# Performance work log

Hardware: AMD Instinct MI355X
Metric: run time of the kernel (lower is better)

## Reference

```python
"""One layer of a conditioned hybrid bidirectional encoder trunk with parallel head groups, applied to two request groups that share the same weights.

Layer (Conformer macaron with adaLN conditioning):
  x += 1/2 * g1 * SwiGLU_1(mod(rmsnorm(x), sh1, sc1))
  x += g2 * W_out[ SWA-GQA-with-sink heads || MLA heads ](mod(rmsnorm(x), sh2, sc2))
  x += 1/2 * g3 * SwiGLU_2(mod(rmsnorm(x), sh3, sc3))
  x  = rmsnorm(x)
where (sh*, sc*, g*) = Linear(silu(c)) per sequence.

Inputs:  x_prompt (BATCH, SEQ, D_MODEL), x_sample (DEC_BATCH, DEC_SEQ, D_MODEL),
         c_prompt (BATCH, D_MODEL), c_sample (DEC_BATCH, D_MODEL), weights stacked over DEPTH.
Outputs: (y_prompt (BATCH, SEQ, D_MODEL), y_sample (DEC_BATCH, DEC_SEQ, D_MODEL)).
"""
import math
import jax, jax.numpy as jnp
from jax import lax
import numpy as np

D_MODEL = 1024
BATCH = 4
SEQ = 8192
DEPTH = 1
DEC_BATCH = 8
DEC_SEQ = 4096

D_FF = 2816
N_HEADS_A = 8
N_KV_A = 2
HEAD_DIM_A = 64
GROUP_A = N_HEADS_A // N_KV_A
WINDOW = 128
BLOCK = 128
N_HEADS_B = 8
Q_LORA = 256
KV_LORA = 128
NOPE_B = 64
ROPE_B = 32
QK_DIM_B = NOPE_B + ROPE_B
V_DIM_B = 64
ROPE_THETA = 10000.0
EPS = 1e-6
A_Q = N_HEADS_A * HEAD_DIM_A
A_KV = N_KV_A * HEAD_DIM_A
IN_WIDTH = A_Q + 2 * A_KV + Q_LORA + KV_LORA + ROPE_B
MIX_WIDTH = N_HEADS_A * HEAD_DIM_A + N_HEADS_B * V_DIM_B
N_MOD = 9


def rmsnorm(x, g):
    xf = x.astype(jnp.float32)
    y = xf * lax.rsqrt(jnp.mean(xf * xf, axis=-1, keepdims=True) + EPS)
    return (y * g.astype(jnp.float32)).astype(x.dtype)


def modulate(h, shift, scale):
    return h * (1 + scale[:, None, :]) + shift[:, None, :]


def rope(x):
    S, d = x.shape[1], x.shape[-1]
    pos = jnp.arange(S, dtype=jnp.float32)
    inv = ROPE_THETA ** (-jnp.arange(0, d, 2, dtype=jnp.float32) / d)
    ang = pos[:, None] * inv[None, :]
    cos = jnp.cos(ang)[None, :, None, :]
    sin = jnp.sin(ang)[None, :, None, :]
    xf = x.astype(jnp.float32)
    x1, x2 = xf[..., : d // 2], xf[..., d // 2:]
    out = jnp.concatenate([x1 * cos - x2 * sin, x2 * cos + x1 * sin], axis=-1)
    return out.astype(x.dtype)


def swiglu(h, wg, wu, wd):
    return (jax.nn.silu(h @ wg) * (h @ wu)) @ wd


def window_attention(q, k, v, sink):
    B, S, H, d = q.shape
    nb = S // BLOCK
    qb = q.reshape(B, nb, BLOCK, N_KV_A, GROUP_A, d)
    pad = ((0, 0), (BLOCK, BLOCK), (0, 0), (0, 0))
    kp = jnp.pad(k, pad).reshape(B, nb + 2, BLOCK, N_KV_A, d)
    vp = jnp.pad(v, pad).reshape(B, nb + 2, BLOCK, N_KV_A, d)
    kw = jnp.concatenate([kp[:, :-2], kp[:, 1:-1], kp[:, 2:]], axis=2)
    vw = jnp.concatenate([vp[:, :-2], vp[:, 1:-1], vp[:, 2:]], axis=2)
    s = jnp.einsum('bnqhgd,bnjhd->bnhgqj', qb, kw).astype(jnp.float32) / math.sqrt(d)
    qi = jnp.arange(BLOCK)[:, None]
    kj = jnp.arange(3 * BLOCK)[None, :]
    band = jnp.abs(kj - BLOCK - qi) <= WINDOW
    kpos = jnp.arange(nb)[:, None] * BLOCK + jnp.arange(3 * BLOCK)[None, :] - BLOCK
    inside = (kpos >= 0) & (kpos < S)
    mask = band[None, :, :] & inside[:, None, :]
    s = jnp.where(mask[None, :, None, None, :, :], s, -1e30)
    sk = sink.astype(jnp.float32).reshape(N_KV_A, GROUP_A)[None, None, :, :, None, None]
    m = jnp.maximum(jnp.max(s, axis=-1, keepdims=True), sk)
    p = jnp.exp(s - m)
    p = p / (jnp.sum(p, axis=-1, keepdims=True) + jnp.exp(sk - m))
    o = jnp.einsum('bnhgqj,bnjhd->bnqhgd', p.astype(v.dtype), vw)
    return o.reshape(B, S, H * d)


def dense_attention(q, k, v):
    B, S, H, dq = q.shape
    nb = S // BLOCK
    qb = q.reshape(B, nb, BLOCK, H, dq).transpose(1, 0, 2, 3, 4)
    scale = 1.0 / math.sqrt(dq)

    def one(qblk):
        s = jnp.einsum('bqhd,bkhd->bhqk', qblk, k).astype(jnp.float32) * scale
        p = jax.nn.softmax(s, axis=-1)
        return jnp.einsum('bhqk,bkhd->bqhd', p.astype(v.dtype), v)

    o = lax.map(one, qb)
    return o.transpose(1, 0, 2, 3, 4).reshape(B, S, H * v.shape[-1])


def token_mixing(h, w_in, swa_q_norm, swa_k_norm, swa_sink, mla_q_lora_norm, mla_w_uq,
                 mla_kv_lora_norm, mla_w_ukv, mla_q_norm, mla_k_norm, w_out):
    B, S, _ = h.shape
    z = h @ w_in
    cuts = np.cumsum([A_Q, A_KV, A_KV, Q_LORA, KV_LORA]).tolist()
    qa, ka, va, cq, ckv, kr = jnp.split(z, cuts, axis=-1)
    qa = rope(rmsnorm(qa.reshape(B, S, N_HEADS_A, HEAD_DIM_A), swa_q_norm))
    ka = rope(rmsnorm(ka.reshape(B, S, N_KV_A, HEAD_DIM_A), swa_k_norm))
    va = va.reshape(B, S, N_KV_A, HEAD_DIM_A)
    oa = window_attention(qa, ka, va, swa_sink)
    qb = (rmsnorm(cq, mla_q_lora_norm) @ mla_w_uq).reshape(B, S, N_HEADS_B, QK_DIM_B)
    kv = (rmsnorm(ckv, mla_kv_lora_norm) @ mla_w_ukv).reshape(B, S, N_HEADS_B, NOPE_B + V_DIM_B)
    k_nope, vb = kv[..., :NOPE_B], kv[..., NOPE_B:]
    k_rope = jnp.broadcast_to(kr[:, :, None, :], (B, S, N_HEADS_B, ROPE_B))
    kb = jnp.concatenate([k_nope, k_rope], axis=-1)
    qb = rmsnorm(qb, mla_q_norm)
    kb = rmsnorm(kb, mla_k_norm)
    qb = jnp.concatenate([qb[..., :NOPE_B], rope(qb[..., NOPE_B:])], axis=-1)
    kb = jnp.concatenate([kb[..., :NOPE_B], rope(kb[..., NOPE_B:])], axis=-1)
    ob = dense_attention(qb, kb, vb)
    return jnp.concatenate([oa, ob], axis=-1) @ w_out


def setup_inputs(seed: int = 0) -> dict:
    key = jax.random.key(seed)
    ks = jax.random.split(key, 32)
    f32 = jnp.float32

    def nrm(k, shape, std):
        return jax.random.normal(k, shape, f32) * std

    def gain(k, dim):
        return 1.0 + 0.02 * jax.random.normal(k, (DEPTH, dim), f32)

    L = DEPTH
    return {
        "x_prompt": nrm(ks[0], (BATCH, SEQ, D_MODEL), 1.0),
        "x_sample": nrm(ks[1], (DEC_BATCH, DEC_SEQ, D_MODEL), 1.0),
        "c_prompt": nrm(ks[2], (BATCH, D_MODEL), 1.0),
        "c_sample": nrm(ks[3], (DEC_BATCH, D_MODEL), 1.0),
        "ada_w": nrm(ks[4], (L, D_MODEL, N_MOD * D_MODEL), D_MODEL ** -0.5),
        "ada_b": nrm(ks[5], (L, N_MOD * D_MODEL), 0.02),
        "ffn1_norm": gain(ks[6], D_MODEL),
        "ffn1_wg": nrm(ks[7], (L, D_MODEL, D_FF), D_MODEL ** -0.5),
        "ffn1_wu": nrm(ks[8], (L, D_MODEL, D_FF), D_MODEL ** -0.5),
        "ffn1_wd": nrm(ks[9], (L, D_FF, D_MODEL), D_FF ** -0.5),
        "mix_norm": gain(ks[10], D_MODEL),
        "w_in": nrm(ks[11], (L, D_MODEL, IN_WIDTH), D_MODEL ** -0.5),
        "swa_q_norm": gain(ks[12], HEAD_DIM_A),
        "swa_k_norm": gain(ks[13], HEAD_DIM_A),
        "swa_sink": nrm(ks[14], (L, N_HEADS_A), 0.5),
        "mla_q_lora_norm": gain(ks[15], Q_LORA),
        "mla_w_uq": nrm(ks[16], (L, Q_LORA, N_HEADS_B * QK_DIM_B), Q_LORA ** -0.5),
        "mla_kv_lora_norm": gain(ks[17], KV_LORA),
        "mla_w_ukv": nrm(ks[18], (L, KV_LORA, N_HEADS_B * (NOPE_B + V_DIM_B)), KV_LORA ** -0.5),
        "mla_q_norm": gain(ks[19], QK_DIM_B),
        "mla_k_norm": gain(ks[20], QK_DIM_B),
        "w_out": nrm(ks[21], (L, MIX_WIDTH, D_MODEL), MIX_WIDTH ** -0.5),
        "ffn2_norm": gain(ks[22], D_MODEL),
        "ffn2_wg": nrm(ks[23], (L, D_MODEL, D_FF), D_MODEL ** -0.5),
        "ffn2_wu": nrm(ks[24], (L, D_MODEL, D_FF), D_MODEL ** -0.5),
        "ffn2_wd": nrm(ks[25], (L, D_FF, D_MODEL), D_FF ** -0.5),
        "final_norm": gain(ks[26], D_MODEL),
    }


def reference(x_prompt, x_sample, c_prompt, c_sample, ada_w, ada_b, ffn1_norm, ffn1_wg, ffn1_wu,
              ffn1_wd, mix_norm, w_in, swa_q_norm, swa_k_norm, swa_sink, mla_q_lora_norm, mla_w_uq,
              mla_kv_lora_norm, mla_w_ukv, mla_q_norm, mla_k_norm, w_out, ffn2_norm, ffn2_wg,
              ffn2_wu, ffn2_wd, final_norm):
    def trunk(x, c):
        for l in range(DEPTH):
            mod = jax.nn.silu(c) @ ada_w[l] + ada_b[l]
            sh1, sc1, g1, sh2, sc2, g2, sh3, sc3, g3 = jnp.split(mod, N_MOD, axis=-1)
            h = modulate(rmsnorm(x, ffn1_norm[l]), sh1, sc1)
            x = x + 0.5 * g1[:, None, :] * swiglu(h, ffn1_wg[l], ffn1_wu[l], ffn1_wd[l])
            h = modulate(rmsnorm(x, mix_norm[l]), sh2, sc2)
            y = token_mixing(h, w_in[l], swa_q_norm[l], swa_k_norm[l], swa_sink[l],
                             mla_q_lora_norm[l], mla_w_uq[l], mla_kv_lora_norm[l], mla_w_ukv[l],
                             mla_q_norm[l], mla_k_norm[l], w_out[l])
            x = x + g2[:, None, :] * y
            h = modulate(rmsnorm(x, ffn2_norm[l]), sh3, sc3)
            x = x + 0.5 * g3[:, None, :] * swiglu(h, ffn2_wg[l], ffn2_wu[l], ffn2_wd[l])
            x = rmsnorm(x, final_norm[l])
        return x

    y_prompt = trunk(x_prompt, c_prompt)
    y_sample = trunk(x_sample, c_sample)
    return (y_prompt, y_sample)
```

## Files before the change

### kernel.hip

```cpp
#include <hip/hip_runtime.h>
#include <hip/hip_cooperative_groups.h>
#include <cstdio>
#include <cstdint>
namespace cg = cooperative_groups;
namespace pg8 {
#define PG8_LAS __attribute__((address_space(3)))
typedef unsigned short bf16_t;
typedef short bf16x8 __attribute__((ext_vector_type(8)));
typedef float f32x4 __attribute__((ext_vector_type(4)));
typedef unsigned u32x4 __attribute__((ext_vector_type(4)));
constexpr int BM = 256, BK = 64, HALF = 128, HTB = HALF * BK * 2  , STAGE_BYTES = 8 * HTB, NXCD = 8, WGM = 8;

__host__ __device__ __forceinline__ int lds_byte(int r, int c) { const int st = (r >> 4) * 2 + (c >> 5), rr = r & 15, cc = c & 31, ob = rr * 64 + cc * 2; return st * 1024 + (ob ^ (((ob >> 9) & 1) << 5)); }
__host__ __device__ __forceinline__ void stage_rc(int b, int& R, int& C) { const int st = b / 1024, sb = b % 1024, swz = sb ^ (((sb >> 9) & 1) << 5); R = (st >> 1) * 16 + swz / 64; C = (st & 1) * 32 + (swz % 64) / 2; }
__host__ __device__ __forceinline__ int perm32(int rho) { const int n = rho >> 4, i = rho & 15; return 8 * (i >> 2) + 4 * n + (i & 3); }
struct Unit { int pm, pn; };
struct Gemm { const bf16_t* A; const bf16_t* Bt; int M, N, K, lda; };

struct StaticOrder {
    int nM, nN, nwg, G, c;
    __host__ __device__ void init(int M, int N, int G_, int c_) { nM = M / BM; nN = N / BM; nwg = nM * nN; G = G_; c = c_; }
    __host__ __device__ bool next(int i, Unit& u) const {
        const long L = (long)i * G + c; if (L >= nwg) return false;
        int wgid = (int)L; { const int q = nwg / NXCD, r = nwg % NXCD, xcd = wgid % NXCD, off = wgid / NXCD; wgid = (xcd < r ? xcd * (q + 1) : r * (q + 1) + (xcd - r) * q) + off; }
// ... 244 lines not shown

struct Args { const float* in[27]; float* out; unsigned char* ws; };

__device__ __forceinline__ void transpose_item(const float* W, int K, int N, bf16_t* WT, int mode, LAS float* scr, int item, int lane) {
    const int nblk = N / 32, kb = item / nblk, nb = item % nblk, k0 = 64 * kb, n0 = 32 * nb;
    int d0 = n0;
    if (mode == 1) d0 = (n0 >> 7) * 256 + (n0 & 127);
    else if (mode == 2) d0 = (n0 >> 7) * 256 + 128 + (n0 & 127);
#pragma unroll 8
    for (int i = 0; i < 32; ++i) { const int kk = 2 * i + (lane >> 5); scr[kk * 33 + (lane & 31)] = W[(size_t)(k0 + kk) * N + n0 + (lane & 31)]; }
    asm volatile("s_waitcnt lgkmcnt(0)" ::: "memory");
    const int c = lane & 7;
#pragma unroll
    for (int j = 0; j < 4; ++j) { const int n = (lane >> 3) + 8 * j; const LAS float* s = scr + (8 * c) * 33 + n;
        u32x4 o; o.x = pk2(s[0 * 33], s[1 * 33]); o.y = pk2(s[2 * 33], s[3 * 33]); o.z = pk2(s[4 * 33], s[5 * 33]); o.w = pk2(s[6 * 33], s[7 * 33]);
        *(u32x4*)(WT + (size_t)(d0 + n) * K + k0 + 8 * c) = o; }
    asm volatile("s_waitcnt lgkmcnt(0)" ::: "memory");
}

typedef const Args __attribute__((address_space(4)))* KArgs0;
__device__ __forceinline__ void phase0(KArgs0 ap, LAS unsigned char* lds, int tid, int wave, int lane) {
    unsigned char* ws = ap->ws;
    {
        LAS float* scr = (LAS float*)(lds + wave * 8704);
        const int gw = blockIdx.x * NWAVES + wave, NGW = gridDim.x * NWAVES;
        constexpr int I_G = (D / 64) * (FF / 32), I_D = (FF / 64) * (D / 32), I_IN = (D / 64) * (INW / 32), I_UQ = (256 / 64) * (768 / 32), I_UKV = (128 / 64) * (1024 / 32), I_OUT = (D / 64) * (D / 32);
        constexpr int NITEMS = 4 * I_G + 2 * I_D + I_IN + I_UQ + I_UKV + I_OUT;
        for (int it = gw; it < NITEMS; it += NGW) {
            int r = it;
            if (r < I_G) { transpose_item(ap->in[7], D, FF, (bf16_t*)(ws + WS_WGU1), 1, scr, r, lane); continue; } r -= I_G;
            if (r < I_G) { transpose_item(ap->in[8], D, FF, (bf16_t*)(ws + WS_WGU1), 2, scr, r, lane); continue; } r -= I_G;
            if (r < I_D) { transpose_item(ap->in[9], FF, D, (bf16_t*)(ws + WS_WD1), 0, scr, r, lane); continue; } r -= I_D;
            if (r < I_G) { transpose_item(ap->in[23], D, FF, (bf16_t*)(ws + WS_WGU2), 1, scr, r, lane); continue; } r -= I_G;
            if (r < I_G) { transpose_item(ap->in[24], D, FF, (bf16_t*)(ws + WS_WGU2), 2, scr, r, lane); continue; } r -= I_G;
            if (r < I_D) { transpose_item(ap->in[25], FF, D, (bf16_t*)(ws + WS_WD2), 0, scr, r, lane); continue; } r -= I_D;
            if (r < I_IN) { transpose_item(ap->in[11], D, INW, (bf16_t*)(ws + WS_WIN), 0, scr, r, lane); continue; } r -= I_IN;
            if (r < I_UQ) { transpose_item(ap->in[16], 256, 768, (bf16_t*)(ws + WS_WUQ), 0, scr, r, lane); continue; } r -= I_UQ;
            if (r < I_UKV) { transpose_item(ap->in[18], 256, 1024, (bf16_t*)(ws + WS_WUKV), 0, scr, r, lane); continue; } r -= I_UKV;
            transpose_item(ap->in[21], D, D, (bf16_t*)(ws + WS_WOUT), 0, scr, r, lane);
        }
        { for (int i = blockIdx.x * NT + tid; i < 1024 * 16; i += gridDim.x * NT) *(u32x4*)(ws + WS_WUKV + (size_t)(i >> 4) * 512 + 256 + (i & 15) * 16) = (u32x4){0u, 0u, 0u, 0u}; }
        { u32x4* p = (u32x4*)(ws + WS_WIN + (size_t)INW * D * 2); const int n16 = (ZW - INW) * D * 2 / 16;
          for (int i = blockIdx.x * NT + tid; i < n16; i += gridDim.x * NT) p[i] = (u32x4){0u, 0u, 0u, 0u}; }
    }
    __syncthreads();
    {
        LAS float* sc = (LAS float*)lds;
        float* mod = (float*)(ws + WS_MOD);
        const float* adaw = ap->in[4]; const float* adab = ap->in[5];
        for (int item = blockIdx.x; item < 18 * 16; item += gridDim.x) {
            const int cb = item % 18, kc = item / 18;
            __syncthreads();
            for (int i = tid; i < 12 * 64; i += NT) { const int s = i >> 6, kk = i & 63;
                const float c = (s < 4) ? ap->in[2][s * D + kc * 64 + kk] : ap->in[3][(s - 4) * D + kc * 64 + kk];
                sc[i] = c / (1.0f + __expf(-c)); }
            __syncthreads();
            const int col = cb * 512 + tid;
            float acc[12];
#pragma unroll
            for (int s = 0; s < 12; ++s) acc[s] = 0.f;
            const float* wp = adaw + (size_t)(kc * 64) * MODW + col;
#pragma unroll 8
            for (int kk = 0; kk < 64; ++kk) { const float w = wp[(size_t)kk * MODW];
#pragma unroll
                for (int s = 0; s < 12; ++s) acc[s] += sc[s * 64 + kk] * w; }
            const float b = (kc == 0) ? adab[col] : 0.f;
#pragma unroll
            for (int s = 0; s < 12; ++s) atomicAdd(mod + s * MODW + col, acc[s] + b);
        }
    }
}

__device__ __forceinline__ void load_row16(const float* x, int lane, float (&v)[16]) {
#pragma unroll
    for (int j = 0; j < 2; ++j) { const f32x4 a = *(const f32x4*)(x + 512 * j + 8 * lane), b = *(const f32x4*)(x + 512 * j + 8 * lane + 4);
        v[8 * j + 0] = a.x; v[8 * j + 1] = a.y; v[8 * j + 2] = a.z; v[8 * j + 3] = a.w; v[8 * j + 4] = b.x; v[8 * j + 5] = b.y; v[8 * j + 6] = b.z; v[8 * j + 7] = b.w; }
}
__device__ __forceinline__ void load_row16(const bf16_t* x, int lane, float (&v)[16]) {
#pragma unroll
    for (int j = 0; j < 2; ++j) { const u32x4 w = *(const u32x4*)(x + 512 * j + 8 * lane);
        v[8 * j + 0] = bflo(w.x); v[8 * j + 1] = bfhi(w.x); v[8 * j + 2] = bflo(w.y); v[8 * j + 3] = bfhi(w.y); v[8 * j + 4] = bflo(w.z); v[8 * j + 5] = bfhi(w.z); v[8 * j + 6] = bflo(w.w); v[8 * j + 7] = bfhi(w.w); }
}
template <class XT>
__device__ __forceinline__ void norm_mod_phase(const XT* x, const float* gain, const float* mod  , int shoff, int seq_shift, bf16_t* H, int wave, int lane) {
    const int gw = blockIdx.x * NWAVES + wave, NGW = gridDim.x * NWAVES;
    float gv[16]; load_row16(gain, lane, gv);
    for (int m = gw; m < GM; m += NGW) {
        float v[16]; load_row16(x + (size_t)m * D, lane, v);
        const float* mp = mod + (size_t)(m >> seq_shift) * MODW + shoff;
        float sh[16], sc[16]; load_row16(mp, lane, sh); load_row16(mp + D, lane, sc);
        float s = 0.f;
#pragma unroll
        for (int e = 0; e < 16; ++e) s += v[e] * v[e];
        const float rstd = 1.0f / sqrtf(wave_sum(s) * (1.0f / D) + EPS);
#pragma unroll
        for (int j = 0; j < 2; ++j) { float y[8];
#pragma unroll
            for (int e = 0; e < 8; ++e) y[e] = v[8 * j + e] * rstd * gv[8 * j + e] * (sc[8 * j + e] + 1.0f) + sh[8 * j + e];
            u32x4 w; w.x = pk2(y[0], y[1]); w.y = pk2(y[2], y[3]); w.z = pk2(y[4], y[5]); w.w = pk2(y[6], y[7]);
            *(u32x4*)(H + (size_t)m * D + 512 * j + 8 * lane) = w; }
    }
}
__device__ __forceinline__ void final_norm_phase(const bf16_t* xb, float* out, const float* gain, int wave, int lane) {
    const int gw = blockIdx.x * NWAVES + wave, NGW = gridDim.x * NWAVES;
    float gv[16]; load_row16(gain, lane, gv);
    for (int m = gw; m < GM; m += NGW) {
        float v[16]; load_row16(xb + (size_t)m * D, lane, v);
        float s = 0.f;
#pragma unroll
        for (int e = 0; e < 16; ++e) s += v[e] * v[e];
        const float rstd = 1.0f / sqrtf(wave_sum(s) * (1.0f / D) + EPS);
#pragma unroll
        for (int j = 0; j < 2; ++j) { float* o = out + (size_t)m * D + 512 * j + 8 * lane;
            *(f32x4*)o = (f32x4){v[8 * j + 0] * rstd * gv[8 * j + 0], v[8 * j + 1] * rstd * gv[8 * j + 1], v[8 * j + 2] * rstd * gv[8 * j + 2], v[8 * j + 3] * rstd * gv[8 * j + 3]};
            *(f32x4*)(o + 4) = (f32x4){v[8 * j + 4] * rstd * gv[8 * j + 4], v[8 * j + 5] * rstd * gv[8 * j + 5], v[8 * j + 6] * rstd * gv[8 * j + 6], v[8 * j + 7] * rstd * gv[8 * j + 7]}; }
    }
}

__device__ __forceinline__ float oct_sum(float v) { v += swz_xor<1>(v); v += swz_xor<2>(v); v += swz_xor<4>(v); return v; }

__device__ __forceinline__ void post1_phase(bf16_t* Z, int Smask, const float* gq, const float* gk, const float* gcq, const float* gckv, int wave, int lane) {
    const int gw = blockIdx.x * NWAVES + wave, NGW = gridDim.x * NWAVES;
    const int sub = lane & 7, hq = lane >> 3;
    float invf[4], gq0[4], gq1[4], gk0[4], gk1[4];
#pragma unroll
    for (int e = 0; e < 4; ++e) { const int i = 4 * sub + e; invf[e] = exp2f(-(float)i * (LOG2_THETA / 32.0f)); gq0[e] = gq[i]; gq1[e] = gq[i + 32]; gk0[e] = gk[i]; gk1[e] = gk[i + 32]; }
    const float gc0 = gcq[4 * lane], gc1 = gcq[4 * lane + 1], gc2 = gcq[4 * lane + 2], gc3 = gcq[4 * lane + 3];
    const float gv0 = gckv[2 * lane], gv1 = gckv[2 * lane + 1];
    const bool kact = lane < 16;
    for (int m = gw; m < GM; m += NGW) {
        bf16_t* z = Z + (size_t)m * ZW;
        u32x2* pq0 = (u32x2*)(z + hq * 64 + 4 * sub); u32x2* pq1 = (u32x2*)(z + hq * 64 + 32 + 4 * sub);
        u32x2* pk0 = (u32x2*)(z + 512 + (hq & 1) * 64 + 4 * sub); u32x2* pk1 = (u32x2*)(z + 512 + (hq & 1) * 64 + 32 + 4 * sub);
        u32x2* pc = (u32x2*)(z + 768) + lane; unsigned* pv = (unsigned*)(z + 1024) + lane;
        const u32x2 wq0 = *pq0, wq1 = *pq1, wk0 = *pk0, wk1 = *pk1, wc = *pc; const unsigned wv = *pv;
        const float pos = (float)(m & Smask);
        float sn[4], cs[4];
#pragma unroll
        for (int e = 0; e < 4; ++e) sincosf(pos * invf[e], &sn[e], &cs[e]);
        {
            const float a[4] = {bflo(wq0.x), bfhi(wq0.x), bflo(wq0.y), bfhi(wq0.y)}, b[4] = {bflo(wq1.x), bfhi(wq1.x), bflo(wq1.y), bfhi(wq1.y)};
            float ss = 0.f;
#pragma unroll
            for (int e = 0; e < 4; ++e) ss += a[e] * a[e] + b[e] * b[e];
            const float rstd = 1.0f / sqrtf(oct_sum(ss) * (1.0f / 64.0f) + EPS) * (0.125f * LOG2E);
            float o0[4], o1[4];
#pragma unroll
            for (int e = 0; e < 4; ++e) { const float y1 = a[e] * rstd * gq0[e], y2 = b[e] * rstd * gq1[e]; o0[e] = y1 * cs[e] - y2 * sn[e]; o1[e] = y2 * cs[e] + y1 * sn[e]; }
            u32x2 w; w.x = pk2(o0[0], o0[1]); w.y = pk2(o0[2], o0[3]); *pq0 = w; w.x = pk2(o1[0], o1[1]); w.y = pk2(o1[2], o1[3]); *pq1 = w;
        }
        {
            const float a[4] = {bflo(wk0.x), bfhi(wk0.x), bflo(wk0.y), bfhi(wk0.y)}, b[4] = {bflo(wk1.x), bfhi(wk1.x), bflo(wk1.y), bfhi(wk1.y)};
            float ss = 0.f;
#pragma unroll
            for (int e = 0; e < 4; ++e) ss += a[e] * a[e] + b[e] * b[e];
            const float rstd = 1.0f / sqrtf(oct_sum(ss) * (1.0f / 64.0f) + EPS);
            float o0[4], o1[4];
#pragma unroll
            for (int e = 0; e < 4; ++e) { const float y1 = a[e] * rstd * gk0[e], y2 = b[e] * rstd * gk1[e]; o0[e] = y1 * cs[e] - y2 * sn[e]; o1[e] = y2 * cs[e] + y1 * sn[e]; }
            if (kact) { u32x2 w; w.x = pk2(o0[0], o0[1]); w.y = pk2(o0[2], o0[3]); *pk0 = w; w.x = pk2(o1[0], o1[1]); w.y = pk2(o1[2], o1[3]); *pk1 = w; }
        }
        {
            const float a0 = bflo(wc.x), a1 = bfhi(wc.x), a2 = bflo(wc.y), a3 = bfhi(wc.y);
            const float rstd = 1.0f / sqrtf(wave_sum((a0 * a0 + a1 * a1) + (a2 * a2 + a3 * a3)) * (1.0f / 256.0f) + EPS);
            u32x2 o; o.x = pk2(a0 * rstd * gc0, a1 * rstd * gc1); o.y = pk2(a2 * rstd * gc2, a3 * rstd * gc3); *pc = o;
        }
        {
            const float a0 = bflo(wv), a1 = bfhi(wv);
            const float rstd = 1.0f / sqrtf(wave_sum(a0 * a0 + a1 * a1) * (1.0f / 128.0f) + EPS);
            *pv = pk2(a0 * rstd * gv0, a1 * rstd * gv1);
        }
    }
}

__device__ __forceinline__ void post2_phase(bf16_t* QB, const bf16_t* KV, const bf16_t* Z, bf16_t* KB, int Smask, const float* gq, const float* gk, int wave, int lane) {
    const int gw = blockIdx.x * NWAVES + wave, NGW = gridDim.x * NWAVES;
    const int sub = lane & 7, h = lane >> 3;
    float gqn[8], gkn[8], gqr[4], gkr[4], invf[2];
#pragma unroll
    for (int e = 0; e < 8; ++e) { gqn[e] = gq[8 * sub + e]; gkn[e] = gk[8 * sub + e]; }
#pragma unroll
    for (int e = 0; e < 2; ++e) { const int i = 2 * sub + e; invf[e] = exp2f(-(float)i * (LOG2_THETA / 16.0f)); gqr[e] = gq[64 + i]; gqr[2 + e] = gq[80 + i]; gkr[e] = gk[64 + i]; gkr[2 + e] = gk[80 + i]; }
    const float qscl = 0.10206207261596577f * LOG2E;
    for (int m = gw; m < GM; m += NGW) {
        bf16_t* q = QB + (size_t)m * 768 + h * 96; const bf16_t* kv = KV + (size_t)m * 1024 + h * 128; bf16_t* kb = KB + (size_t)m * 768 + h * 96;
        const bf16_t* kr = Z + (size_t)m * ZW + 1152;
        const u32x4 wq = *(const u32x4*)(q + 8 * sub); const unsigned wqa = *(const unsigned*)(q + 64 + 2 * sub), wqb = *(const unsigned*)(q + 80 + 2 * sub);
        const u32x4 wk = *(const u32x4*)(kv + 8 * sub); const unsigned wka = *(const unsigned*)(kr + 2 * sub), wkb = *(const unsigned*)(kr + 16 + 2 * sub);
        const float pos = (float)(m & Smask);
        float sn[2], cs[2];
#pragma unroll
        for (int e = 0; e < 2; ++e) sincosf(pos * invf[e], &sn[e], &cs[e]);
        {
            const float n[8] = {bflo(wq.x), bfhi(wq.x), bflo(wq.y), bfhi(wq.y), bflo(wq.z), bfhi(wq.z), bflo(wq.w), bfhi(wq.w)};
            const float r0[2] = {bflo(wqa), bfhi(wqa)}, r1[2] = {bflo(wqb), bfhi(wqb)};
            float ss = r0[0] * r0[0] + r0[1] * r0[1] + r1[0] * r1[0] + r1[1] * r1[1];
#pragma unroll
            for (int e = 0; e < 8; ++e) ss += n[e] * n[e];
            const float rstd = 1.0f / sqrtf(oct_sum(ss) * (1.0f / 96.0f) + EPS) * qscl;
            u32x4 o; o.x = pk2(n[0] * rstd * gqn[0], n[1] * rstd * gqn[1]); o.y = pk2(n[2] * rstd * gqn[2], n[3] * rstd * gqn[3]);
            o.z = pk2(n[4] * rstd * gqn[4], n[5] * rstd * gqn[5]); o.w = pk2(n[6] * rstd * gqn[6], n[7] * rstd * gqn[7]);
            float a[2], b[2];
#pragma unroll
            for (int e = 0; e < 2; ++e) { const float y0 = r0[e] * rstd * gqr[e], y1 = r1[e] * rstd * gqr[2 + e]; a[e] = y0 * cs[e] - y1 * sn[e]; b[e] = y1 * cs[e] + y0 * sn[e]; }
            *(u32x4*)(q + 8 * sub) = o; *(unsigned*)(q + 64 + 2 * sub) = pk2(a[0], a[1]); *(unsigned*)(q + 80 + 2 * sub) = pk2(b[0], b[1]);
        }
        {
            const float n[8] = {bflo(wk.x), bfhi(wk.x), bflo(wk.y), bfhi(wk.y), bflo(wk.z), bfhi(wk.z), bflo(wk.w), bfhi(wk.w)};
            const float r0[2] = {bflo(wka), bfhi(wka)}, r1[2] = {bflo(wkb), bfhi(wkb)};
            float ss = r0[0] * r0[0] + r0[1] * r0[1] + r1[0] * r1[0] + r1[1] * r1[1];
#pragma unroll
            for (int e = 0; e < 8; ++e) ss += n[e] * n[e];
            const float rstd = 1.0f / sqrtf(oct_sum(ss) * (1.0f / 96.0f) + EPS);
            u32x4 o; o.x = pk2(n[0] * rstd * gkn[0], n[1] * rstd * gkn[1]); o.y = pk2(n[2] * rstd * gkn[2], n[3] * rstd * gkn[3]);
            o.z = pk2(n[4] * rstd * gkn[4], n[5] * rstd * gkn[5]); o.w = pk2(n[6] * rstd * gkn[6], n[7] * rstd * gkn[7]);
            float a[2], b[2];
#pragma unroll
            for (int e = 0; e < 2; ++e) { const float y0 = r0[e] * rstd * gkr[e], y1 = r1[e] * rstd * gkr[2 + e]; a[e] = y0 * cs[e] - y1 * sn[e]; b[e] = y1 * cs[e] + y0 * sn[e]; }
            *(u32x4*)(kb + 8 * sub) = o; *(unsigned*)(kb + 64 + 2 * sub) = pk2(a[0], a[1]); *(unsigned*)(kb + 80 + 2 * sub) = pk2(b[0], b[1]);
        }
    }
}

#define XB_TMO      128
#define XB_XCNT(j)  (256  + 64 * (j))
#define XB_XSUB(j)  (1280 + 64 * (j))
#define XB_XGEN(j)  (2304 + 64 * (j))
#define XB_TOP      3328
#define XB_TOPGEN   3392
#define XCD_BAR_WORDS 3456
#define XB_SPIN_CAP (1u << 22)

__device__ __forceinline__ unsigned xb_ld(unsigned* p)              { return __hip_atomic_load(p, __ATOMIC_RELAXED, __HIP_MEMORY_SCOPE_AGENT); }
__device__ __forceinline__ unsigned xb_add(unsigned* p, unsigned v) { return __hip_atomic_fetch_add(p, v, __ATOMIC_RELAXED, __HIP_MEMORY_SCOPE_AGENT); }
__device__ __forceinline__ unsigned xb_xcc_id() { return (unsigned)__builtin_amdgcn_s_getreg((3 << 11) | 20) & 0xFu; }
#define XB_SPIN(cond, bar) do { unsigned _sp = 0; while (cond) { __builtin_amdgcn_s_sleep(1); \
    if ((++_sp & 255u) == 0u) { if (xb_ld(&(bar)[XB_TMO])) break; if (_sp > XB_SPIN_CAP) { atomicAdd(&(bar)[XB_TMO], 1u); break; } } } } while (0)

struct XcdBarrier {
    unsigned* bar; unsigned x;
    volatile LAS unsigned* st;
};

__device__ __forceinline__ XcdBarrier xcd_barrier_post(unsigned* bar, volatile LAS unsigned* st, bool leader) {
    XcdBarrier b; b.bar = bar; b.x = xb_xcc_id(); b.st = st;
    if (leader) (void)xb_add(&bar[XB_XCNT(b.x)], 1u);
    return b;
}
__device__ __forceinline__ void xcd_barrier_complete(unsigned* bar, unsigned x, unsigned& nloc, unsigned& nx) {
    const unsigned G = gridDim.x * gridDim.y * gridDim.z;
    unsigned sum, cnt, mine, sp = 0u;
    for (;;) {
        sum = 0u; cnt = 0u; mine = 0u;
#pragma unroll
        for (unsigned j = 0; j < 16; ++j) { const unsigned c = xb_ld(&bar[XB_XCNT(j)]); sum += c; cnt += (c > 0u) ? 1u : 0u; mine = (j == x) ? c : mine; }
        if (sum == G) break;
        __builtin_amdgcn_s_sleep(1);
        if ((++sp & 255u) == 0u) { if (xb_ld(&bar[XB_TMO])) break; if (sp > XB_SPIN_CAP) { atomicAdd(&bar[XB_TMO], 1u); break; } }
    }
    nloc = mine > 0u ? mine : 1u; nx = cnt > 0u ? cnt : 1u;
}

__device__ __forceinline__ void xcd_barrier(const XcdBarrier& b, bool leader) {
    asm volatile("s_waitcnt vmcnt(0)" ::: "memory");
    __syncthreads();
    if (leader) {
        unsigned* bar = b.bar;
        __builtin_amdgcn_s_waitcnt(0);
        unsigned nloc = b.st[0], nx = b.st[1];
        if (nloc == 0u) { xcd_barrier_complete(bar, b.x, nloc, nx); b.st[0] = nloc; b.st[1] = nx; }
        const unsigned old = xb_add(&bar[XB_XSUB(b.x)], 1u);
        const unsigned gen = old / nloc;
        if (old + 1u == (gen + 1u) * nloc) {
            __builtin_amdgcn_fence(__ATOMIC_RELEASE, "agent");
            asm volatile("s_waitcnt vmcnt(0)" ::: "memory");
            const unsigned og = xb_add(&bar[XB_TOP], 1u);
            const unsigned tg = og / nx;
            if (og + 1u == (tg + 1u) * nx) xb_add(&bar[XB_TOPGEN], 1u);
            else XB_SPIN(xb_ld(&bar[XB_TOPGEN]) == tg, bar);
            __builtin_amdgcn_fence(__ATOMIC_ACQUIRE, "agent");
            xb_add(&bar[XB_XGEN(b.x)], 1u);
            asm volatile("s_waitcnt vmcnt(0)" ::: "memory");
        } else {
            XB_SPIN(xb_ld(&bar[XB_XGEN(b.x)]) == gen, bar);
            __builtin_amdgcn_fence(__ATOMIC_ACQUIRE, "agent");
            asm volatile("s_waitcnt vmcnt(0)" ::: "memory");
        }
    }
    __syncthreads();
}

__device__ __forceinline__ int crow(int r, int hi) { return (r & 3) + 8 * (r >> 2) + 4 * hi; }
#define MFMA32(a, b, c) __builtin_amdgcn_mfma_f32_32x32x16_bf16((a), (b), (c), 0, 0, 0)
constexpr int ATT_VP = 192;
template <int DQ> struct AttnCfg { static constexpr int KP = DQ * 2 + 16, KBUF = 64 * KP, VBUF = 64 * ATT_VP, CPR = DQ / 8, NKCH = 64 * CPR; };

template <int DQ, bool SWA>
__device__ __forceinline__ void attn_unit(const bf16_t* Qp, int ldq, const bf16_t* Kp, int ldk, const bf16_t* Vp, int ldv, bf16_t* Op, int ldo,
                                          int S, int q0, float sink_l2, LAS unsigned char* lds, int tid, int wave, int lane) {
    typedef AttnCfg<DQ> C;
    constexpr int NKS = DQ / 16;
    LAS unsigned char* Kb = lds;
    LAS unsigned char* Vb = lds + 2 * C::KBUF;
    LAS float* scr = (LAS float*)(lds + 2 * C::KBUF + 2 * C::VBUF) + wave * 64;
    const int r = lane & 31, h = lane >> 5;
    const int qw = q0 + wave * 32;
    bf16x8 qf[NKS];
#pragma unroll
    for (int ks = 0; ks < NKS; ++ks) qf[ks] = *(const bf16x8*)(Qp + (size_t)(qw + r) * ldq + 16 * ks + 8 * h);
    int t_lo = 0, t_hi = S / 64;
    if (SWA) { const int lo = q0 - 128 < 0 ? 0 : q0 - 128, hi = q0 + 384 > S ? S : q0 + 384; t_lo = lo / 64; t_hi = hi / 64; }
    const int vrow = tid >> 3, vch = tid & 7;
    const int k0row = tid / C::CPR, k0ch = tid % C::CPR;
    const int k1idx = tid + 512; const bool k1on = k1idx < C::NKCH; const int k1row = k1idx / C::CPR, k1ch = k1idx % C::CPR;
    u32x4 rvA, rk0A, rk1A = (u32x4){0u, 0u, 0u, 0u};
    const unsigned vofs = (unsigned)(vrow * ldv + vch * 8), k0ofs = (unsigned)(k0row * ldk + k0ch * 8), k1ofs = (unsigned)(k1row * ldk + k1ch * 8);
#define ATT_GLOAD(X, t) do { const bf16_t* Vt_ = Vp + (size_t)(t) * 64 * ldv; const bf16_t* Kt_ = Kp + (size_t)(t) * 64 * ldk; \
        rv##X = *(const u32x4*)(Vt_ + vofs); \
        rk0##X = *(const u32x4*)(Kt_ + k0ofs); \
        if (k1on) rk1##X = *(const u32x4*)(Kt_ + k1ofs); } while (0)
#define ATT_LSTORE(X, b) do { *(LAS u32x4*)(Vb + (b) * C::VBUF + vrow * ATT_VP + vch * 16) = rv##X; \
        *(LAS u32x4*)(Kb + (b) * C::KBUF + k0row * C::KP + k0ch * 16) = rk0##X; \
        if (k1on) *(LAS u32x4*)(Kb + (b) * C::KBUF + k1row * C::KP + k1ch * 16) = rk1##X; } while (0)
    float mref = SWA ? sink_l2 : 0.0f;
    f32x16 o0, o1, o2, negm;
#pragma unroll
    for (int i = 0; i < 16; ++i) { o0[i] = 0.f; o1[i] = 0.f; o2[i] = 0.f; negm[i] = -mref; }
    const bf16x8 ones = (bf16x8){0x3F80, 0x3F80, 0x3F80, 0x3F80, 0x3F80, 0x3F80, 0x3F80, 0x3F80};
    const int koff = r * C::KP + 16 * h;
    const int voff = (4 * h + ((lane & 15) >> 2)) * ATT_VP + ((lane >> 4) & 1) * 32 + (lane & 3) * 8;
    ATT_GLOAD(A, t_lo); ATT_LSTORE(A, 0);
    if (t_lo + 1 < t_hi) ATT_GLOAD(A, t_lo + 1);
    __syncthreads();
    auto step = [&](const int t, const int cur, u32x4& rvX, u32x4& rk0X, u32x4& rk1X) __attribute__((always_inline)) {
        bool need = true;
        if (SWA) need = (64 * t + 63 >= qw - 128) && (64 * t <= qw + 31 + 128);
        if (need) {
            const LAS unsigned char* kb = Kb + cur * C::KBUF + koff;
            bf16x8 ka[NKS], kc[NKS];
#pragma unroll
            for (int ks = 0; ks < NKS; ++ks) { ka[ks] = *(const LAS bf16x8*)(kb + ks * 32); kc[ks] = *(const LAS bf16x8*)(kb + 32 * C::KP + ks * 32); }
            __builtin_amdgcn_sched_barrier(0);
            f32x16 p0 = negm, p1 = negm;
#pragma unroll
            for (int ks = 0; ks < NKS; ++ks) { p0 = MFMA32(ka[ks], qf[ks], p0); p1 = MFMA32(kc[ks], qf[ks], p1); }
            __builtin_amdgcn_sched_barrier(0);
            const LAS unsigned char* vb = Vb + cur * C::VBUF + voff;
            v4i16_t vl0[4], vh0[4], vl1[4], vh1[4];
#pragma unroll
            for (int s = 0; s < 4; ++s) {
                vl0[s] = __builtin_amdgcn_ds_read_tr16_b64_v4i16((LAS v4i16_t*)(vb + (16 * s) * ATT_VP));
                vh0[s] = __builtin_amdgcn_ds_read_tr16_b64_v4i16((LAS v4i16_t*)(vb + (16 * s + 8) * ATT_VP));
                vl1[s] = __builtin_amdgcn_ds_read_tr16_b64_v4i16((LAS v4i16_t*)(vb + (16 * s) * ATT_VP + 64));
                vh1[s] = __builtin_amdgcn_ds_read_tr16_b64_v4i16((LAS v4i16_t*)(vb + (16 * s + 8) * ATT_VP + 64));
            }
            __builtin_amdgcn_sched_barrier(0);
            if (SWA) {
                const int qpos = qw + r, kb0 = 64 * t + 4 * h;
#pragma unroll
                for (int i = 0; i < 16; ++i) { const int kp = kb0 + (i & 3) + 8 * (i >> 2); const int d0_ = kp - qpos, d1_ = d0_ + 32;
                    if (d0_ > 128 || d0_ < -128) p0[i] = -1e30f; if (d1_ > 128 || d1_ < -128) p1[i] = -1e30f; }
            }
            float mx = fmaxf(p0[0], p1[0]);
#pragma unroll
            for (int i = 1; i < 16; ++i) mx = fmaxf(mx, fmaxf(p0[i], p1[i]));
            mx = xhalf_max(mx);
            if (__any(mx > 8.0f)) {
                const float dl = fmaxf(mx, 0.0f), alpha = __builtin_amdgcn_exp2f(-dl);
                mref += dl;
#pragma unroll
                for (int i = 0; i < 16; ++i) { p0[i] -= dl; p1[i] -= dl; negm[i] = -mref; }
                if (h == 0) scr[r] = alpha;
                asm volatile("s_waitcnt lgkmcnt(0)" ::: "memory");
#pragma unroll
                for (int g = 0; g < 4; ++g) { const f32x4 av = *(const LAS f32x4*)(scr + 8 * g + 4 * h);
#pragma unroll
                    for (int j = 0; j < 4; ++j) { o0[4 * g + j] *= av[j]; o1[4 * g + j] *= av[j]; o2[4 * g + j] *= av[j]; } }
                asm volatile("s_waitcnt lgkmcnt(0)" ::: "memory");
            }
#pragma unroll
            for (int i = 0; i < 16; ++i) { p0[i] = __builtin_amdgcn_exp2f(p0[i]); p1[i] = __builtin_amdgcn_exp2f(p1[i]); }
            bf16x8 pf[4];
#pragma unroll
            for (int s2 = 0; s2 < 2; ++s2) {
                u32x4 w0, w1;
                w0.x = pk2(p0[8 * s2 + 0], p0[8 * s2 + 1]); w0.y = pk2(p0[8 * s2 + 2], p0[8 * s2 + 3]); w0.z = pk2(p0[8 * s2 + 4], p0[8 * s2 + 5]); w0.w = pk2(p0[8 * s2 + 6], p0[8 * s2 + 7]);
                w1.x = pk2(p1[8 * s2 + 0], p1[8 * s2 + 1]); w1.y = pk2(p1[8 * s2 + 2], p1[8 * s2 + 3]); w1.z = pk2(p1[8 * s2 + 4], p1[8 * s2 + 5]); w1.w = pk2(p1[8 * s2 + 6], p1[8 * s2 + 7]);
                pf[s2] = __builtin_bit_cast(bf16x8, w0); pf[2 + s2] = __builtin_bit_cast(bf16x8, w1);
            }
            __builtin_amdgcn_sched_barrier(0);
#pragma unroll
            for (int s = 0; s < 4; ++s) {
                const bf16x8 v0 = (bf16x8){vl0[s][0], vl0[s][1], vl0[s][2], vl0[s][3], vh0[s][0], vh0[s][1], vh0[s][2], vh0[s][3]};
                const bf16x8 v1 = (bf16x8){vl1[s][0], vl1[s][1], vl1[s][2], vl1[s][3], vh1[s][0], vh1[s][1], vh1[s][2], vh1[s][3]};
                o0 = MFMA32(pf[s], v0, o0);
                o1 = MFMA32(pf[s], v1, o1);
                o2 = MFMA32(pf[s], ones, o2);
            }
        }
        if (t + 1 < t_hi) { *(LAS u32x4*)(Vb + (cur ^ 1) * C::VBUF + vrow * ATT_VP + vch * 16) = rvX;
            *(LAS u32x4*)(Kb + (cur ^ 1) * C::KBUF + k0row * C::KP + k0ch * 16) = rk0X;
            if (k1on) *(LAS u32x4*)(Kb + (cur ^ 1) * C::KBUF + k1row * C::KP + k1ch * 16) = rk1X; }
        if (t + 2 < t_hi) { const bf16_t* Vt_ = Vp + (size_t)(t + 2) * 64 * ldv; const bf16_t* Kt_ = Kp + (size_t)(t + 2) * 64 * ldk;
            rvX = *(const u32x4*)(Vt_ + vofs);
            rk0X = *(const u32x4*)(Kt_ + k0ofs);
            if (k1on) rk1X = *(const u32x4*)(Kt_ + k1ofs); }
        __syncthreads();
    };
    for (int t = t_lo; t < t_hi; t += 2) { step(t, 0, rvA, rk0A, rk1A); step(t + 1, 1, rvA, rk0A, rk1A); }
    if (SWA) { if (h == 0) scr[r] = __builtin_amdgcn_exp2f(sink_l2 - mref); asm volatile("s_waitcnt lgkmcnt(0)" ::: "memory"); }
#pragma unroll
    for (int g = 0; g < 4; ++g) { f32x4 sv = (f32x4){0.f, 0.f, 0.f, 0.f}; if (SWA) sv = *(const LAS f32x4*)(scr + 8 * g + 4 * h);
#pragma unroll
        for (int j = 0; j < 4; ++j) { const int q = qw + 8 * g + 4 * h + j; bf16_t* op = Op + (size_t)q * ldo + r; const float rl = 1.0f / (o2[4 * g + j] + sv[j]);
            op[0] = (bf16_t)f2bf(o0[4 * g + j] * rl); op[32] = (bf16_t)f2bf(o1[4 * g + j] * rl); } }
    asm volatile("s_waitcnt lgkmcnt(0)" ::: "memory");
#undef ATT_GLOAD
#undef ATT_LSTORE
}

template <class Epi>
__device__ __forceinline__ void run_gemm(LAS unsigned char* lds, const bf16_t* A, int lda, const bf16_t* Bt, int N, int K, const Epi& E, int tid) {
    int bx = (int)blockIdx.x; asm volatile("" : "+s"(bx), "+s"(A), "+s"(Bt));
    pg8::Gemm g{A, Bt, GM, N, K, lda}; pg8::StaticOrder S; S.init(GM, N, (int)gridDim.x, bx);
    pg8::gemm_phase<Epi, pg8::StaticOrder, true, true>(lds, g, S, E, tid);
}

typedef const Args __attribute__((address_space(4)))* KArgs;
#define PHASE_BEGIN() KArgs ap = (KArgs)__builtin_amdgcn_kernarg_segment_ptr(); asm volatile("" : "+s"(ap)); \
    unsigned char* ws = ap->ws; (void)ws; \
    int lane; asm volatile("v_mbcnt_lo_u32_b32 %0, -1, 0\n\tv_mbcnt_hi_u32_b32 %0, -1, %0" : "=v"(lane)); const int wave = wave_s, tid = wave_s * 64 + lane; (void)tid; \
    const float* xin = ap->in[g]; (void)xin; float* out = ap->out + (size_t)g * GM * D; (void)out; \
    const float* mod = (const float*)(ws + WS_MOD) + (size_t)(g ? 4 : 0) * MODW; (void)mod; \
    const int S = g ? 4096 : 8192, seq_shift = g ? 12 : 13, nseq = g ? 8 : 4; (void)S; (void)seq_shift; (void)nseq
#define WSP(off) ((bf16_t*)(ws + (off)))

__global__ void __launch_bounds__(NT, 2) fwd_kernel(Args a) {
    extern __shared__ __attribute__((aligned(16))) unsigned char lds_raw[];
    cg::grid_group grid = cg::this_grid();
    LAS unsigned char* lds = (LAS unsigned char*)lds_raw;
    const int wave_s = __builtin_amdgcn_readfirstlane((int)threadIdx.x >> 6);
    volatile LAS unsigned* bar_st = (volatile LAS unsigned*)(lds + 131072);
    if (threadIdx.x < 2) bar_st[threadIdx.x] = 0u;
    __syncthreads();
    { const int g = 0; PHASE_BEGIN(); (void)xcd_barrier_post((unsigned*)(ws + WS_BAR), bar_st, tid == 0); phase0(ap, lds, tid, wave, lane); }
    grid.sync();
#define SEAM() do { const int g = 0; PHASE_BEGIN(); XcdBarrier b_; b_.bar = (unsigned*)(ws + WS_BAR); b_.x = xb_xcc_id(); b_.st = bar_st; xcd_barrier(b_, tid == 0); } while (0)

    for (int g = 0; g < 2; ++g) {
        { PHASE_BEGIN(); norm_mod_phase(xin, ap->in[6], mod, 0, seq_shift, WSP(WS_H), wave, lane); }
        SEAM();
        { PHASE_BEGIN(); run_gemm(lds, WSP(WS_H), D, WSP(WS_WGU1), 2 * FF, D, pg8::EpiSwiGLU{WSP(WS_ACT), FF}, tid); }
        SEAM();
        { PHASE_BEGIN(); run_gemm(lds, WSP(WS_ACT), FF, WSP(WS_WD1), D, FF, pg8::EpiResid<true>{xin, WSP(WS_XB), mod + 2 * D, seq_shift, 0.5f}, tid); }
        SEAM();
        { PHASE_BEGIN(); norm_mod_phase((const bf16_t*)WSP(WS_XB), ap->in[10], mod, 3 * D, seq_shift, WSP(WS_H), wave, lane); }
        SEAM();
        { PHASE_BEGIN(); run_gemm(lds, WSP(WS_H), D, WSP(WS_WIN), ZW, D, pg8::EpiPlain{WSP(WS_Z), ZW}, tid); }
        SEAM();
        { PHASE_BEGIN(); post1_phase(WSP(WS_Z), S - 1, ap->in[12], ap->in[13], ap->in[15], ap->in[17], wave, lane); }
        SEAM();
        { PHASE_BEGIN(); run_gemm(lds, WSP(WS_Z) + 768, ZW, WSP(WS_WUQ), 768, 256, pg8::EpiPlain{WSP(WS_QB), 768}, tid); }
        { PHASE_BEGIN(); run_gemm(lds, WSP(WS_Z) + 1024, ZW, WSP(WS_WUKV), 1024, 256, pg8::EpiPlain{WSP(WS_KV), 1024}, tid); }
        SEAM();
        { PHASE_BEGIN(); post2_phase(WSP(WS_QB), WSP(WS_KV), WSP(WS_Z), WSP(WS_KB), S - 1, ap->in[19], ap->in[20], wave, lane); }
        SEAM();
        {
            PHASE_BEGIN();
            bf16_t* H = WSP(WS_H); bf16_t* Z = WSP(WS_Z); bf16_t* QB = WSP(WS_QB); bf16_t* KV = WSP(WS_KV); bf16_t* KB = WSP(WS_KB);
            const int nqb = S / 256, nunits = nseq * 8 * nqb;
            const int G = (int)gridDim.x, bx = (int)blockIdx.x;
            const int vcu = (G % 8 == 0) ? (bx % 8) * (G / 8) + bx / 8 : bx;
            for (int u = vcu; u < 2 * nunits; u += G) {
                const bool dense = u < nunits; const int uu = dense ? u : u - nunits;
                const int qb = uu % nqb, hd = (uu / nqb) & 7, s = uu / (nqb * 8);
                const size_t r0 = (size_t)s * S;
                if (dense)
                    attn_unit<96, false>(QB + r0 * 768 + hd * 96, 768, KB + r0 * 768 + hd * 96, 768, KV + r0 * 1024 + hd * 128 + 64, 1024,
                                         H + r0 * 1024 + 512 + hd * 64, 1024, S, qb * 256, 0.f, lds, tid, wave, lane);
                else
                    attn_unit<64, true>(Z + r0 * ZW + hd * 64, ZW, Z + r0 * ZW + 512 + (hd >> 2) * 64, ZW, Z + r0 * ZW + 640 + (hd >> 2) * 64, ZW,
                                        H + r0 * 1024 + hd * 64, 1024, S, qb * 256, ap->in[14][hd] * LOG2E, lds, tid, wave, lane);
            }
        }
        SEAM();
        { PHASE_BEGIN(); run_gemm(lds, WSP(WS_H), D, WSP(WS_WOUT), D, D, pg8::EpiResid<false>{WSP(WS_XB), WSP(WS_XB), mod + 5 * D, seq_shift, 1.0f}, tid); }
        SEAM();
        { PHASE_BEGIN(); norm_mod_phase((const bf16_t*)WSP(WS_XB), ap->in[22], mod, 6 * D, seq_shift, WSP(WS_H), wave, lane); }
        SEAM();
        { PHASE_BEGIN(); run_gemm(lds, WSP(WS_H), D, WSP(WS_WGU2), 2 * FF, D, pg8::EpiSwiGLU{WSP(WS_ACT), FF}, tid); }
        SEAM();
        { PHASE_BEGIN(); run_gemm(lds, WSP(WS_ACT), FF, WSP(WS_WD2), D, FF, pg8::EpiResid<false>{WSP(WS_XB), WSP(WS_XB), mod + 8 * D, seq_shift, 0.5f}, tid); }
        SEAM();
        { PHASE_BEGIN(); final_norm_phase((const bf16_t*)WSP(WS_XB), out, ap->in[26], wave, lane); }
    }
}

extern "C" void kernel_launch(void* const* d_in, const int* in_sizes, int n_in, void* d_out, int out_size, void* d_ws, size_t ws_size, hipStream_t stream) {
    static int grid = 0;
    if (grid == 0) {
        int dev = 0, cus = 0, per_cu = 0;
        hipGetDevice(&dev);
        hipDeviceGetAttribute(&cus, hipDeviceAttributeMultiprocessorCount, dev);
        hipFuncSetAttribute((const void*)fwd_kernel, hipFuncAttributeMaxDynamicSharedMemorySize, LDS_BYTES);
        hipOccupancyMaxActiveBlocksPerMultiprocessor(&per_cu, (const void*)fwd_kernel, NT, LDS_BYTES);
        if (per_cu < 1) per_cu = 1;
        if (per_cu > 1) per_cu = 1;
        grid = cus * per_cu;
        if (n_in != 27 || ws_size < WS_END) fprintf(stderr, "kernel_launch: unexpected n_in %d or ws_size %zu\n", n_in, ws_size);
    }
    hipMemsetAsync((char*)d_ws, 0, CTL_ZERO_BYTES, stream);
    Args a{};
    for (int i = 0; i < 27; ++i) a.in[i] = (const float*)d_in[i];
    a.out = (float*)d_out; a.ws = (unsigned char*)d_ws;
    void* args[] = {&a};
    hipError_t e = hipLaunchCooperativeKernel((const void*)fwd_kernel, dim3(grid), dim3(NT), args, LDS_BYTES, stream);
    if (e != hipSuccess) fprintf(stderr, "cooperative launch failed: %s (grid %d)\n", hipGetErrorString(e), grid);
}
```

Baseline: 4.472 ms.

## Stagger PV matmul across waves with triple-buffered V tiles in attention

The attention loop now keeps three V buffers in LDS. Half the waves (wave >= 4) defer their P·V MFMAs by one KV step and run them at the start of the next iteration. The aim is to desynchronise the waves so that QK MFMAs, softmax exp work and PV MFMAs from different waves overlap instead of all waves hitting the same phase together. In exchange it uses more LDS for the extra V buffer and moves the scratch area, keeps pf live across iterations (more registers), and adds a trailing barrier. The deferred pf-then-rescale ordering must stay consistent with the online softmax rescaling.

```diff
diff --git a/kernel.hip b/kernel.hip
--- a/kernel.hip
+++ b/kernel.hip
@@ -570,9 +570,10 @@
     constexpr int NKS = DQ / 16;
     LAS unsigned char* Kb = lds;
     LAS unsigned char* Vb = lds + 2 * C::KBUF;
-    LAS float* scr = (LAS float*)(lds + 2 * C::KBUF + 2 * C::VBUF) + wave * 64;
+    LAS float* scr = (LAS float*)(lds + 2 * C::KBUF + 3 * C::VBUF) + wave * 64;
     const int r = lane & 31, h = lane >> 5;
     const int qw = q0 + wave * 32;
+    const bool late = wave >= 4;
     bf16x8 qf[NKS];
 #pragma unroll
     for (int ks = 0; ks < NKS; ++ks) qf[ks] = *(const bf16x8*)(Qp + (size_t)(qw + r) * ldq + 16 * ks + 8 * h);
@@ -581,30 +582,54 @@
     const int vrow = tid >> 3, vch = tid & 7;
     const int k0row = tid / C::CPR, k0ch = tid % C::CPR;
     const int k1idx = tid + 512; const bool k1on = k1idx < C::NKCH; const int k1row = k1idx / C::CPR, k1ch = k1idx % C::CPR;
-    u32x4 rvA, rk0A, rk1A = (u32x4){0u, 0u, 0u, 0u};
+    u32x4 rv, rk0, rk1 = (u32x4){0u, 0u, 0u, 0u};
     const unsigned vofs = (unsigned)(vrow * ldv + vch * 8), k0ofs = (unsigned)(k0row * ldk + k0ch * 8), k1ofs = (unsigned)(k1row * ldk + k1ch * 8);
-#define ATT_GLOAD(X, t) do { const bf16_t* Vt_ = Vp + (size_t)(t) * 64 * ldv; const bf16_t* Kt_ = Kp + (size_t)(t) * 64 * ldk; \
-        rv##X = *(const u32x4*)(Vt_ + vofs); \
-        rk0##X = *(const u32x4*)(Kt_ + k0ofs); \
-        if (k1on) rk1##X = *(const u32x4*)(Kt_ + k1ofs); } while (0)
-#define ATT_LSTORE(X, b) do { *(LAS u32x4*)(Vb + (b) * C::VBUF + vrow * ATT_VP + vch * 16) = rv##X; \
-        *(LAS u32x4*)(Kb + (b) * C::KBUF + k0row * C::KP + k0ch * 16) = rk0##X; \
-        if (k1on) *(LAS u32x4*)(Kb + (b) * C::KBUF + k1row * C::KP + k1ch * 16) = rk1##X; } while (0)
+#define ATT_GLOAD(t) do { const bf16_t* Vt_ = Vp + (size_t)(t) * 64 * ldv; const bf16_t* Kt_ = Kp + (size_t)(t) * 64 * ldk; \
+        rv = *(const u32x4*)(Vt_ + vofs); rk0 = *(const u32x4*)(Kt_ + k0ofs); if (k1on) rk1 = *(const u32x4*)(Kt_ + k1ofs); } while (0)
+#define ATT_LSTORE(kbyte, vbyte) do { *(LAS u32x4*)(Vb + (vbyte) + vrow * ATT_VP + vch * 16) = rv; \
+        *(LAS u32x4*)(Kb + (kbyte) + k0row * C::KP + k0ch * 16) = rk0; \
+        if (k1on) *(LAS u32x4*)(Kb + (kbyte) + k1row * C::KP + k1ch * 16) = rk1; } while (0)
     float mref = SWA ? sink_l2 : 0.0f;
     f32x16 o0, o1, o2, negm;
 #pragma unroll
     for (int i = 0; i < 16; ++i) { o0[i] = 0.f; o1[i] = 0.f; o2[i] = 0.f; negm[i] = -mref; }
     const bf16x8 ones = (bf16x8){0x3F80, 0x3F80, 0x3F80, 0x3F80, 0x3F80, 0x3F80, 0x3F80, 0x3F80};
+    bf16x8 pf[4] = {ones, ones, ones, ones};
+    bool pend = false;
     const int koff = r * C::KP + 16 * h;
     const int voff = (4 * h + ((lane & 15) >> 2)) * ATT_VP + ((lane >> 4) & 1) * 32 + (lane & 3) * 8;
-    ATT_GLOAD(A, t_lo); ATT_LSTORE(A, 0);
-    if (t_lo + 1 < t_hi) ATT_GLOAD(A, t_lo + 1);
+    auto pv = [&](const int vbyte) __attribute__((always_inline)) {
+        const LAS unsigned char* vb = Vb + vbyte + voff;
+        v4i16_t vl0[4], vh0[4], vl1[4], vh1[4];
+#pragma unroll
+        for (int s = 0; s < 4; ++s) {
+            vl0[s] = __builtin_amdgcn_ds_read_tr16_b64_v4i16((LAS v4i16_t*)(vb + (16 * s) * ATT_VP));
+            vh0[s] = __builtin_amdgcn_ds_read_tr16_b64_v4i16((LAS v4i16_t*)(vb + (16 * s + 8) * ATT_VP));
+            vl1[s] = __builtin_amdgcn_ds_read_tr16_b64_v4i16((LAS v4i16_t*)(vb + (16 * s) * ATT_VP + 64));
+            vh1[s] = __builtin_amdgcn_ds_read_tr16_b64_v4i16((LAS v4i16_t*)(vb + (16 * s + 8) * ATT_VP + 64));
+        }
+        __builtin_amdgcn_sched_barrier(0);
+#pragma unroll
+        for (int s = 0; s < 4; ++s) {
+            const bf16x8 v0 = (bf16x8){vl0[s][0], vl0[s][1], vl0[s][2], vl0[s][3], vh0[s][0], vh0[s][1], vh0[s][2], vh0[s][3]};
+            const bf16x8 v1 = (bf16x8){vl1[s][0], vl1[s][1], vl1[s][2], vl1[s][3], vh1[s][0], vh1[s][1], vh1[s][2], vh1[s][3]};
+            o0 = MFMA32(pf[s], v0, o0);
+            o1 = MFMA32(pf[s], v1, o1);
+            o2 = MFMA32(pf[s], ones, o2);
+        }
+        __builtin_amdgcn_sched_barrier(0);
+    };
+    ATT_GLOAD(t_lo); ATT_LSTORE(0, 0);
+    if (t_lo + 1 < t_hi) ATT_GLOAD(t_lo + 1);
     __syncthreads();
-    auto step = [&](const int t, const int cur, u32x4& rvX, u32x4& rk0X, u32x4& rk1X) __attribute__((always_inline)) {
+    int vprev = 2 * C::VBUF, vcur = 0, vnext = C::VBUF;
+    auto step = [&](const int t, const int kcur) __attribute__((always_inline)) {
         bool need = true;
         if (SWA) need = (64 * t + 63 >= qw - 128) && (64 * t <= qw + 31 + 128);
+        if (late && pend) pv(vprev);
+        pend = false;
         if (need) {
-            const LAS unsigned char* kb = Kb + cur * C::KBUF + koff;
+            const LAS unsigned char* kb = Kb + kcur * C::KBUF + koff;
             bf16x8 ka[NKS], kc[NKS];
 #pragma unroll
             for (int ks = 0; ks < NKS; ++ks) { ka[ks] = *(const LAS bf16x8*)(kb + ks * 32); kc[ks] = *(const LAS bf16x8*)(kb + 32 * C::KP + ks * 32); }
@@ -612,16 +637,6 @@
             f32x16 p0 = negm, p1 = negm;
 #pragma unroll
             for (int ks = 0; ks < NKS; ++ks) { p0 = MFMA32(ka[ks], qf[ks], p0); p1 = MFMA32(kc[ks], qf[ks], p1); }
-            __builtin_amdgcn_sched_barrier(0);
-            const LAS unsigned char* vb = Vb + cur * C::VBUF + voff;
-            v4i16_t vl0[4], vh0[4], vl1[4], vh1[4];
-#pragma unroll
-            for (int s = 0; s < 4; ++s) {
-                vl0[s] = __builtin_amdgcn_ds_read_tr16_b64_v4i16((LAS v4i16_t*)(vb + (16 * s) * ATT_VP));
-                vh0[s] = __builtin_amdgcn_ds_read_tr16_b64_v4i16((LAS v4i16_t*)(vb + (16 * s + 8) * ATT_VP));
-                vl1[s] = __builtin_amdgcn_ds_read_tr16_b64_v4i16((LAS v4i16_t*)(vb + (16 * s) * ATT_VP + 64));
-                vh1[s] = __builtin_amdgcn_ds_read_tr16_b64_v4i16((LAS v4i16_t*)(vb + (16 * s + 8) * ATT_VP + 64));
-            }
             __builtin_amdgcn_sched_barrier(0);
             if (SWA) {
                 const int qpos = qw + r, kb0 = 64 * t + 4 * h;
@@ -648,7 +663,6 @@
             }
 #pragma unroll
             for (int i = 0; i < 16; ++i) { p0[i] = __builtin_amdgcn_exp2f(p0[i]); p1[i] = __builtin_amdgcn_exp2f(p1[i]); }
-            bf16x8 pf[4];
 #pragma unroll
             for (int s2 = 0; s2 < 2; ++s2) {
                 u32x4 w0, w1;
@@ -657,25 +671,15 @@
                 pf[s2] = __builtin_bit_cast(bf16x8, w0); pf[2 + s2] = __builtin_bit_cast(bf16x8, w1);
             }
             __builtin_amdgcn_sched_barrier(0);
-#pragma unroll
-            for (int s = 0; s < 4; ++s) {
-                const bf16x8 v0 = (bf16x8){vl0[s][0], vl0[s][1], vl0[s][2], vl0[s][3], vh0[s][0], vh0[s][1], vh0[s][2], vh0[s][3]};
-                const bf16x8 v1 = (bf16x8){vl1[s][0], vl1[s][1], vl1[s][2], vl1[s][3], vh1[s][0], vh1[s][1], vh1[s][2], vh1[s][3]};
-                o0 = MFMA32(pf[s], v0, o0);
-                o1 = MFMA32(pf[s], v1, o1);
-                o2 = MFMA32(pf[s], ones, o2);
-            }
-        }
-        if (t + 1 < t_hi) { *(LAS u32x4*)(Vb + (cur ^ 1) * C::VBUF + vrow * ATT_VP + vch * 16) = rvX;
-            *(LAS u32x4*)(Kb + (cur ^ 1) * C::KBUF + k0row * C::KP + k0ch * 16) = rk0X;
-            if (k1on) *(LAS u32x4*)(Kb + (cur ^ 1) * C::KBUF + k1row * C::KP + k1ch * 16) = rk1X; }
-        if (t + 2 < t_hi) { const bf16_t* Vt_ = Vp + (size_t)(t + 2) * 64 * ldv; const bf16_t* Kt_ = Kp + (size_t)(t + 2) * 64 * ldk;
-            rvX = *(const u32x4*)(Vt_ + vofs);
-            rk0X = *(const u32x4*)(Kt_ + k0ofs);
-            if (k1on) rk1X = *(const u32x4*)(Kt_ + k1ofs); }
+            if (!late) pv(vcur); else pend = true;
+        }
+        if (t + 1 < t_hi) ATT_LSTORE((kcur ^ 1) * C::KBUF, vnext);
+        if (t + 2 < t_hi) ATT_GLOAD(t + 2);
+        { const int tmp = vprev; vprev = vcur; vcur = vnext; vnext = tmp; }
         __syncthreads();
     };
-    for (int t = t_lo; t < t_hi; t += 2) { step(t, 0, rvA, rk0A, rk1A); step(t + 1, 1, rvA, rk0A, rk1A); }
+    for (int t = t_lo; t < t_hi; t += 2) { step(t, 0); step(t + 1, 1); }
+    if (late && pend) pv(vprev);
     if (SWA) { if (h == 0) scr[r] = __builtin_amdgcn_exp2f(sink_l2 - mref); asm volatile("s_waitcnt lgkmcnt(0)" ::: "memory"); }
 #pragma unroll
     for (int g = 0; g < 4; ++g) { f32x4 sv = (f32x4){0.f, 0.f, 0.f, 0.f}; if (SWA) sv = *(const LAS f32x4*)(scr + 8 * g + 4 * h);
@@ -683,6 +687,7 @@
         for (int j = 0; j < 4; ++j) { const int q = qw + 8 * g + 4 * h + j; bf16_t* op = Op + (size_t)q * ldo + r; const float rl = 1.0f / (o2[4 * g + j] + sv[j]);
             op[0] = (bf16_t)f2bf(o0[4 * g + j] * rl); op[32] = (bf16_t)f2bf(o1[4 * g + j] * rl); } }
     asm volatile("s_waitcnt lgkmcnt(0)" ::: "memory");
+    __syncthreads();
 #undef ATT_GLOAD
 #undef ATT_LSTORE
 }
```

After: 4.392 ms. Within noise of the previous version (-1.8%).
